# Performance work log

Hardware: AMD Instinct MI355X
Metric: run time of the kernel (lower is better)

## Reference

```python
import math
import jax, jax.numpy as jnp
from jax import lax
import numpy as np


D_MODEL = 2048
BATCH = 4
SEQ = 8192
DEPTH = 2

META = 16
CHUNK = 128
PAD = CHUNK - META
QBLK = 128
NEG = -1e30
EPS = 1e-6
MIX_WIDTH = D_MODEL // 2

SSD_HEAD_DIM = 64
SSD_INNER = MIX_WIDTH
SSD_HEADS = SSD_INNER // SSD_HEAD_DIM
SSD_GROUPS = 2
SSD_STATE = 128
CONV_W = 4
SSD_CONV_CH = SSD_INNER + 2 * SSD_GROUPS * SSD_STATE

ML_HEADS = 4
ML_V = MIX_WIDTH // ML_HEADS
ML_QK = ML_V // 2
ML_WIDTH = ML_HEADS * ML_V

DA_HEADS = 8
DA_V = MIX_WIDTH // DA_HEADS
DA_QK = DA_V // 2
DA_WIDTH = DA_HEADS * DA_V
ROT_DIM = DA_QK // 4
ROPE_THETA = 500000.0

PEER_HEADS = 8
PEER_TOPK = 16
N_KEYS = 128
N_EXPERTS = N_KEYS * N_KEYS
PK_HALF = 128
PEER_BLOCK = 128

IN_SIZES = (SSD_INNER, SSD_CONV_CH, SSD_HEADS,
            ML_HEADS * ML_QK, ML_HEADS * ML_QK, ML_WIDTH, ML_HEADS, ML_HEADS, ML_WIDTH,
            DA_HEADS * 2 * DA_QK, DA_HEADS * 2 * DA_QK, DA_WIDTH,
            3 * D_MODEL)
N_IN = sum(IN_SIZES)


def rms_norm(x, w):
    xf = x.astype(jnp.float32)
    y = xf * lax.rsqrt(jnp.mean(xf * xf, axis=-1, keepdims=True) + EPS)
    return (y * w.astype(jnp.float32)).astype(x.dtype)


def pad_front(t, value=0.0):
    widths = [(0, 0), (PAD, 0)] + [(0, 0)] * (t.ndim - 2)
    return jnp.pad(t, widths, constant_values=value)


def rope_tables(pos):
    inv_freq = ROPE_THETA ** (-jnp.arange(0, ROT_DIM, 2, dtype=jnp.float32) / ROT_DIM)
    ang = pos.astype(jnp.float32)[..., None] * inv_freq
    return jnp.cos(ang), jnp.sin(ang)


def apply_partial_rope(t, cos, sin):
    tf = t.astype(jnp.float32)
    c = cos[:, :, None, None, :]
    s = sin[:, :, None, None, :]
    t1 = tf[..., :ROT_DIM // 2]
    t2 = tf[..., ROT_DIM // 2:ROT_DIM]
    out = jnp.concatenate([t1 * c - t2 * s, t2 * c + t1 * s, tf[..., ROT_DIM:]], axis=-1)
    return out.astype(t.dtype)


def causal_depthwise_conv(x, w, bias):
    y = lax.conv_general_dilated(x, w[:, None, :].astype(x.dtype), window_strides=(1,),
                                 padding=[(CONV_W - 1, 0)],
                                 dimension_numbers=('NWC', 'WIO', 'NWC'),
                                 feature_group_count=x.shape[-1])
    return y + bias.astype(x.dtype)


def ssd_chunked(x, log_a, bmat, cmat):
    b, lp, nh, p = x.shape
    g, n = bmat.shape[2], bmat.shape[3]
    e = nh // g
    c = lp // CHUNK
    x = x.reshape(b, c, CHUNK, g, e, p)
    bmat = bmat.reshape(b, c, CHUNK, g, n)
    cmat = cmat.reshape(b, c, CHUNK, g, n)
    a_cs = jnp.cumsum(log_a.reshape(b, c, CHUNK, g, e).transpose(0, 3, 4, 1, 2), axis=-1)
    causal = jnp.tril(jnp.ones((CHUNK, CHUNK), dtype=bool))
    decay = jnp.exp(jnp.where(causal, a_cs[..., :, None] - a_cs[..., None, :], -jnp.inf))
    cb = jnp.einsum('bclgn,bcsgn->bgcls', cmat, bmat)
    y_diag = jnp.einsum('bgecls,bcsgep->bclgep', cb[:, :, None] * decay, x)
    to_end = jnp.exp(a_cs[..., -1:] - a_cs)
    states = jnp.einsum('bclgn,bgecl,bclgep->cbgepn', bmat, to_end, x)
    chunk_decay = jnp.exp(a_cs[..., -1]).transpose(3, 0, 1, 2)

    def step(carry, inp):
        st, dec = inp
        return carry * dec[..., None, None] + st, carry

    init = jnp.zeros(states.shape[1:], states.dtype)
    _, prev = lax.scan(step, init, (states, chunk_decay))
    y_off = jnp.einsum('bclgn,cbgepn,bgecl->bclgep', cmat, prev, jnp.exp(a_cs))
    return (y_diag + y_off).reshape(b, lp, nh, p)


def mlstm_chunked(q, k, v, i_pre, log_f):
    b, lp, h, dk = q.shape
    dv = v.shape[-1]
    c = lp // CHUNK
    q = q.reshape(b, c, CHUNK, h, dk)
    k = k.reshape(b, c, CHUNK, h, dk)
    v = v.reshape(b, c, CHUNK, h, dv)
    i_pre = i_pre.reshape(b, c, CHUNK, h).transpose(0, 3, 1, 2)
    log_f = log_f.reshape(b, c, CHUNK, h).transpose(0, 3, 1, 2)
    f_cs = jnp.cumsum(log_f, axis=-1)
    f_tot = f_cs[..., -1]
    causal = jnp.tril(jnp.ones((CHUNK, CHUNK), dtype=bool))
    log_d = jnp.where(causal, f_cs[..., :, None] - f_cs[..., None, :] + i_pre[..., None, :], -jnp.inf)
    log_w = f_tot[..., None] - f_cs + i_pre
    m_loc = jnp.max(log_w, axis=-1)
    w = jnp.exp(log_w - m_loc[..., None])
    c_loc = jnp.einsum('bhcs,bcshv,bcshk->cbhvk', w, v, k)
    n_loc = jnp.einsum('bhcs,bcshk->cbhk', w, k)

    def step(carry, inp):
        c_prev, n_prev, m_prev = carry
        c_l, n_l, m_l, f_t = inp
        m_new = jnp.maximum(f_t + m_prev, m_l)
        s_prev = jnp.exp(f_t + m_prev - m_new)
        s_loc = jnp.exp(m_l - m_new)
        c_new = s_prev[..., None, None] * c_prev + s_loc[..., None, None] * c_l
        n_new = s_prev[..., None] * n_prev + s_loc[..., None] * n_l
        return (c_new, n_new, m_new), (c_prev, n_prev, m_prev)

    init = (jnp.zeros(c_loc.shape[1:], c_loc.dtype), jnp.zeros(n_loc.shape[1:], n_loc.dtype),
            jnp.full((b, h), NEG, jnp.float32))
    _, (c_prev, n_prev, m_prev) = lax.scan(
        step, init, (c_loc, n_loc, m_loc.transpose(2, 0, 1), f_tot.transpose(2, 0, 1)))
    log_inter = f_cs + m_prev.transpose(1, 2, 0)[..., None]
    m_t = jnp.maximum(jnp.max(log_d, axis=-1), log_inter)
    s = jnp.einsum('bclhk,bcshk->bhcls', q, k) * jnp.exp(log_d - m_t[..., None])
    inter = jnp.exp(log_inter - m_t)
    num = (jnp.einsum('bhcls,bcshv->bclhv', s, v)
           + jnp.einsum('bclhk,cbhvk->bclhv', q, c_prev) * inter.transpose(0, 2, 3, 1)[..., None])
    den = jnp.sum(s, axis=-1) + jnp.einsum('bclhk,cbhk->bhcl', q, n_prev) * inter
    den = jnp.maximum(jnp.abs(den), jnp.exp(-m_t)).transpose(0, 2, 3, 1)
    return (num / den[..., None]).reshape(b, lp, h, dv)


def diff_attention(q, k, v, lam):
    b, lp, h, _, dk = q.shape
    nblk = lp // QBLK
    q_blocks = q.reshape(b, nblk, QBLK, h, 2, dk).swapaxes(0, 1)
    key_pos = jnp.arange(lp)
    scale = dk ** -0.5

    def one_block(args):
        q_blk, blk = args
        q_pos = blk * QBLK + jnp.arange(QBLK)
        s = jnp.einsum('bqhmd,bkhmd->bhmqk', q_blk, k).astype(jnp.float32) * scale
        allowed = (key_pos[None, :] <= q_pos[:, None]) & (key_pos[None, :] >= PAD)
        p = jax.nn.softmax(jnp.where(allowed, s, NEG), axis=-1)
        a = p[:, :, 0] - lam * p[:, :, 1]
        return jnp.einsum('bhqk,bkhd->bqhd', a.astype(v.dtype), v)

    o = lax.map(one_block, (q_blocks, jnp.arange(nblk)))
    return o.swapaxes(0, 1).reshape(b, lp, h, -1)


def hybrid_mixer(h, cos, sin, lam_init, w_in, conv_w, conv_b, dt_bias, a_log, d_skip, ssd_norm_w,
                 i_bias, f_bias, ml_norm_w, lq1, lk1, lq2, lk2, diff_norm_w,
                 w_bs, w_bm, w_bd, w_out):
    b, L, _ = h.shape
    f32 = jnp.float32
    proj = h @ w_in
    (z, xbc, dt_raw, mq, mk, mv, mi, mf, mo, aq, ak, av, gates) = jnp.split(
        proj, np.cumsum(IN_SIZES)[:-1].tolist(), axis=-1)

    xbc = jax.nn.silu(causal_depthwise_conv(xbc, conv_w, conv_b))
    xs, bm, cm = jnp.split(xbc, [SSD_INNER, SSD_INNER + SSD_GROUPS * SSD_STATE], axis=-1)
    xs = xs.reshape(b, L, SSD_HEADS, SSD_HEAD_DIM)
    bm = bm.reshape(b, L, SSD_GROUPS, SSD_STATE)
    cm = cm.reshape(b, L, SSD_GROUPS, SSD_STATE)
    dt = jax.nn.softplus(dt_raw.astype(f32) + dt_bias.astype(f32))
    log_a = dt * -jnp.exp(a_log.astype(f32))
    y = ssd_chunked(pad_front(xs * dt[..., None]), pad_front(log_a), pad_front(bm), pad_front(cm))[:, PAD:]
    y = y + d_skip.astype(f32)[:, None] * xs
    y_ssd = rms_norm(y.reshape(b, L, SSD_INNER) * jax.nn.silu(z.astype(f32)), ssd_norm_w).astype(h.dtype)

    q = mq.reshape(b, L, ML_HEADS, ML_QK)
    k = mk.reshape(b, L, ML_HEADS, ML_QK) * ML_QK ** -0.5
    v = mv.reshape(b, L, ML_HEADS, ML_V)
    i_pre = mi.astype(f32) + i_bias.astype(f32)
    log_f = jax.nn.log_sigmoid(mf.astype(f32) + f_bias.astype(f32))
    ht = mlstm_chunked(pad_front(q), pad_front(k), pad_front(v), pad_front(i_pre, NEG), pad_front(log_f))[:, PAD:]
    ht = rms_norm(ht, ml_norm_w.reshape(ML_HEADS, ML_V))
    y_ml = (jax.nn.sigmoid(mo.astype(f32)) * ht.reshape(b, L, ML_WIDTH)).astype(h.dtype)

    qa = apply_partial_rope(aq.reshape(b, L, DA_HEADS, 2, DA_QK), cos, sin)
    ka = apply_partial_rope(ak.reshape(b, L, DA_HEADS, 2, DA_QK), cos, sin)
    va = av.reshape(b, L, DA_HEADS, DA_V)
    lam = (jnp.exp(jnp.sum(lq1.astype(f32) * lk1.astype(f32)))
           - jnp.exp(jnp.sum(lq2.astype(f32) * lk2.astype(f32))) + lam_init)
    o = diff_attention(pad_front(qa), pad_front(ka), pad_front(va), lam)[:, PAD:]
    y_da = (rms_norm(o, diff_norm_w) * (1.0 - lam_init)).reshape(b, L, DA_WIDTH).astype(h.dtype)

    g_s, g_m, g_d = jnp.split(jax.nn.sigmoid(gates), 3, axis=-1)
    merged = g_s * (y_ssd @ w_bs) + g_m * (y_ml @ w_bm) + g_d * (y_da @ w_bd)
    return merged @ w_out


def peer_ffn(h, w_q, sub_keys, u_tab, v_tab):
    b, L, d = h.shape
    q = (h @ w_q).reshape(b, L, PEER_HEADS, 2, PK_HALF)
    s = jnp.einsum('blhmd,mhnd->blhmn', q, sub_keys).astype(jnp.float32)
    top_s, top_i = lax.top_k(s, PEER_TOPK)
    cand_s = (top_s[..., 0, :, None] + top_s[..., 1, None, :]).reshape(b, L, PEER_HEADS, PEER_TOPK * PEER_TOPK)
    cand_i = (top_i[..., 0, :, None] * N_KEYS + top_i[..., 1, None, :]).reshape(b, L, PEER_HEADS, PEER_TOPK * PEER_TOPK)
    best_s, best_pos = lax.top_k(cand_s, PEER_TOPK)
    idx = jnp.take_along_axis(cand_i, best_pos, axis=-1)
    gate = jax.nn.softmax(best_s, axis=-1).astype(h.dtype)
    n_tok = b * L
    n_pad = (-n_tok) % PEER_BLOCK
# ... rest of the reference not shown
```

## Files before the change

kernel.hip:

```cpp
#include <hip/hip_runtime.h>
#include <cstdio>
#include <cstdint>

#ifndef MK_N_LAUNCHES
#define MK_N_LAUNCHES 1
#endif

constexpr int NB = 4, SEQ = 8192, DM = 2048, META = 16, PADR = 112;
constexpr int TPB = SEQ + META + PADR;
constexpr int TP = NB * TPB;
constexpr int N_IN = 14872;
constexpr int NA_COLS = 35 * 256;
constexpr int NG_COLS = 6144;
constexpr float EPS = 1e-6f;
constexpr int NEXP = 16384;
constexpr int DEPTH = 2;
constexpr float PEER_USCALE = 64.f, PEER_VSCALE = 16.f;

constexpr size_t MiB = 1u << 20;
constexpr size_t WS_CTL = 0, CTL_ZERO_BYTES = 1 * MiB;
constexpr size_t WS_ROPE = 1 * MiB;
constexpr size_t WS_HMETA = 3 * MiB + 256 * 1024;
constexpr size_t WS_RSTD = 3 * MiB + 768 * 1024;
constexpr size_t WS_SMALL = 4 * MiB;
// ... 12 lines not shown
constexpr size_t WS_Z = 365 * MiB;
constexpr size_t WS_MO = 430 * MiB;
constexpr size_t WS_AQ = 495 * MiB;
constexpr size_t WS_MV = 560 * MiB;
constexpr size_t WS_OVL = 625 * MiB;
constexpr size_t WS_XBC = WS_OVL;
constexpr size_t WS_MQ = WS_XBC + (size_t)TP * 1536 * 2;
constexpr size_t WS_MK = WS_MQ + (size_t)TP * 512 * 2;
constexpr size_t WS_AK = WS_MK + (size_t)TP * 512 * 2;
constexpr size_t WS_AV = WS_AK + (size_t)TP * 1024 * 2;
constexpr size_t WS_VT = WS_AV + (size_t)TP * 1024 * 2;
constexpr size_t WS_GATES = WS_OVL;
constexpr size_t WS_SCORES = WS_OVL;
constexpr size_t WS_Y = WS_Z;
constexpr size_t WS_PK = WS_OVL;
constexpr size_t WS_H8 = WS_AQ;
constexpr size_t WS_QP = WS_Z;
constexpr size_t WS_IDX = WS_OVL + 390 * MiB;
constexpr size_t WS_GATE = WS_IDX + (size_t)TP * 128 * 4;
constexpr size_t WS_XCB = WS_VT + (size_t)TP * 1024 * 2;
constexpr size_t WS_XCX = WS_GATE + (size_t)TP * 128 * 4;
constexpr size_t WS_END = WS_XCX + (size_t)TP * 1024 * 2;
static_assert(WS_XCB + (size_t)TP * 512 * 2 <= WS_OVL + 390 * MiB, "overlay");
static_assert(WS_END <= 1168891328ull, "workspace budget (sum of the inputs)");

constexpr int CW_TMO = 0;
constexpr int CW_BAR = 4096;
constexpr int CW_QUEUE = 8192;

constexpr int LDS_BYTES = 163840;
constexpr int LDSCTL_OFF = LDS_BYTES - 512, MISC_OFF = LDSCTL_OFF + 64;
// ... 22 lines not shown
    return v;
}
DI float sigmoidf_(float x) { return __builtin_amdgcn_rcpf(1.f + __builtin_amdgcn_exp2f(-1.4426950408889634f * x)); }
DI float siluf_(float x) { return x * sigmoidf_(x); }
DI unsigned pk4f8(float a, float b, float c, float d) { int pk = __builtin_amdgcn_cvt_pk_fp8_f32(a, b, 0, false); pk = __builtin_amdgcn_cvt_pk_fp8_f32(c, d, pk, true); return (unsigned)pk; }
typedef __bf16 bf16x32v __attribute__((ext_vector_type(32)));
typedef unsigned u32x6v __attribute__((ext_vector_type(6)));
DI unsigned fp6enc(float x) {
    const unsigned ux = __builtin_bit_cast(unsigned, x);
    const float a = fminf(__builtin_fabsf(x), 7.5f);
    unsigned u = __builtin_bit_cast(unsigned, a); u += 0x7FFFFu + ((u >> 20) & 1u);
    const unsigned cn = (u >> 20) - (126u << 3);
    const unsigned cs = (unsigned)__builtin_rintf(a * 8.f);
    return ((ux >> 31) << 5) | (a < 1.f ? cs : cn);
}
constexpr float PEER_HS = 8.f, PEER_LO = 32.f;
constexpr float G8_ASCALE = 16.f, G8_BSCALE = 1024.f;

namespace pg8 {
#define PG8_LAS __attribute__((address_space(3)))
typedef unsigned short bf16_t;
typedef short bf16x8 __attribute__((ext_vector_type(8)));
typedef float f32x4 __attribute__((ext_vector_type(4)));
typedef unsigned u32x4 __attribute__((ext_vector_type(4)));
typedef int i32x4 __attribute__((ext_vector_type(4)));
constexpr int BM = 256, BK = 64, HALF = 128, HTB = HALF * BK * 2, STAGE_BYTES = 8 * HTB, NXCD = 8, WGM = 6;

__host__ __device__ __forceinline__ int lds_byte(int r, int c) { const int st = (r >> 4) * 2 + (c >> 5), rr = r & 15, cc = c & 31, ob = rr * 64 + cc * 2; return st * 1024 + (ob ^ (((ob >> 9) & 1) << 5)); }
__host__ __device__ __forceinline__ void stage_rc(int b, int& R, int& C) { const int st = b / 1024, sb = b % 1024, swz = sb ^ (((sb >> 9) & 1) << 5); R = (st >> 1) * 16 + swz / 64; C = (st & 1) * 32 + (swz % 64) / 2; }
__host__ __device__ __forceinline__ int perm32(int rho) { const int n = rho >> 4, i = rho & 15; return 8 * (i >> 2) + 4 * n + (i & 3); }

// ... 262 lines not shown
        transpose_item(p.peer_wq + (size_t)layer * DM * DM, DM, DM, WTQ, CmOff{0}, nullptr, scr, r / (DM / 32), r % (DM / 32), F.lane);
    }
    {
        bf16* SKP = (bf16*)(F.ws + WS_SKP);
        const float* sk = p.sub_keys + (size_t)layer * 2 * 8 * 128 * 128;
        const int gt = F.bid * 512 + F.tid, NT = F.G * 512;
        for (int it = gt; it < 2048 * 256 / 8; it += NT) {
            const int n = it >> 5, k0 = (it & 31) * 8, h = n >> 8, m = (n >> 7) & 1, key = n & 127;
            v4u o = (v4u){0u, 0u, 0u, 0u};
            if ((k0 >> 7) == m) { const float* s = sk + (((size_t)m * 8 + h) * 128 + key) * 128 + (k0 & 127);
                const f32x4 a = *(const f32x4*)s, b = *(const f32x4*)(s + 4);
                o.x = pk2(a.x, a.y); o.y = pk2(a.z, a.w); o.z = pk2(b.x, b.y); o.w = pk2(b.z, b.w); }
            *(v4u*)(SKP + (size_t)n * 256 + k0) = o;
        }
    }
    {
        const float* su = p.peer_u + (size_t)layer * NEXP * DM;
        unsigned* PU = (unsigned*)(F.ws + WS_PU);
        const size_t gt = (size_t)F.bid * 512 + F.tid, NT = (size_t)F.G * 512, n32 = (size_t)NEXP * DM / 32;
        for (size_t it = gt; it < n32; it += NT) {
            const float* s_ = su + it * 32; bf16x32v bv;
#pragma unroll
            for (int j = 0; j < 8; ++j) { const f32x4 a = __builtin_nontemporal_load((const f32x4*)(s_ + 4 * j)) * PEER_USCALE;
                bv[4 * j] = (__bf16)a.x; bv[4 * j + 1] = (__bf16)a.y; bv[4 * j + 2] = (__bf16)a.z; bv[4 * j + 3] = (__bf16)a.w; }
            const u32x6v o = __builtin_amdgcn_cvt_scalef32_pk32_fp6_bf16(bv, 1.0f);
            unsigned* d = PU + it * 6; *(v2u*)d = (v2u){o[0], o[1]}; *(v2u*)(d + 2) = (v2u){o[2], o[3]}; *(v2u*)(d + 4) = (v2u){o[4], o[5]};
        }
    }
    {
        const float* sv = p.peer_v + (size_t)layer * NEXP * DM;
        v2u* VS = (v2u*)(F.ws + WS_PV);
        constexpr int TROW = 2056;
        __syncthreads();
        for (int tl = F.bid; tl < NEXP / 64; tl += F.G) {
            const int e0 = 64 * tl;
            for (int it = 0; it < 64; ++it) { const int idx = F.tid + 512 * it, row = idx >> 9, c4 = idx & 511;
                const f32x4 a = __builtin_nontemporal_load((const f32x4*)(sv + (size_t)(e0 + row) * DM + 4 * c4)) * PEER_VSCALE;
                int pk = __builtin_amdgcn_cvt_pk_fp8_f32(a.x, a.y, 0, false); pk = __builtin_amdgcn_cvt_pk_fp8_f32(a.z, a.w, pk, true);
                *(LAS unsigned*)(F.lds + row * TROW + 4 * c4) = (unsigned)pk; }
            __syncthreads();
            for (int it = 0; it < 32; ++it) { const int idx = F.tid + 512 * it, sl = idx >> 6, e = idx & 63;
                VS[(size_t)sl * NEXP + e0 + e] = *(const LAS v2u*)(F.lds + e * TROW + 8 * sl); }
            __syncthreads();
        }
    }
}

DI void ph_norm(Frame& F, const float* w, bool init_from_x, bool add_y = false, bool w8 = false, bool wx = false) {
    const Params& p = F.p;
    bf16* U = (bf16*)(F.ws + WS_U);
    const int gw = F.bid * NWAVES + F.wave, NGW = F.G * NWAVES;
    for (int r = gw; r < TP; r += NGW) {
        v4u* o = (v4u*)(U + (size_t)r * DM) + F.lane;
        v2u* o8 = (v2u*)(F.ws + WS_U8 + (size_t)r * DM) + F.lane;
        float* h = hrow(p, F.ws, r);
        if (!h) {
#pragma unroll
            for (int j = 0; j < 4; ++j) { o[64 * j] = (v4u){0u, 0u, 0u, 0u}; if (w8) o8[64 * j] = (v2u){0u, 0u}; }
            continue;
        }
        const float* src = h;
        if (init_from_x) { const int b = r / TPB, q = r - b * TPB; src = (q >= 128) ? p.x + ((size_t)b * SEQ + (q - 128)) * DM : p.meta + (size_t)(q - PADR) * DM; }
        f32x4 v[8]; float s = 0.f;
// ... 4 lines not shown
            for (int j = 0; j < 4; ++j) { const v4u t = *(const v4u*)(yr + 512 * j + 8 * F.lane); v[2 * j] = v[2 * j] + (f32x4){bflo(t.x), bfhi(t.x), bflo(t.y), bfhi(t.y)}; v[2 * j + 1] = v[2 * j + 1] + (f32x4){bflo(t.z), bfhi(t.z), bflo(t.w), bfhi(t.w)}; } }
#pragma unroll
        for (int j = 0; j < 8; ++j) s += (v[j].x * v[j].x + v[j].y * v[j].y) + (v[j].z * v[j].z + v[j].w * v[j].w);
        if (init_from_x || add_y) {
#pragma unroll
            for (int j = 0; j < 4; ++j) { *(f32x4*)(h + 512 * j + 8 * F.lane) = v[2 * j]; *(f32x4*)(h + 512 * j + 8 * F.lane + 4) = v[2 * j + 1]; }
        }
        const float rstd = rsqrtf(wave_sum(s) * (1.f / DM) + EPS);
#pragma unroll
        for (int j = 0; j < 4; ++j) {
            const f32x4 w0 = *(const f32x4*)(w + 512 * j + 8 * F.lane), w1 = *(const f32x4*)(w + 512 * j + 8 * F.lane + 4);
            const f32x4 a = v[2 * j] * rstd * w0, b = v[2 * j + 1] * rstd * w1;
            v4u q; q.x = pk2(a.x, a.y); q.y = pk2(a.z, a.w); q.z = pk2(b.x, b.y); q.w = pk2(b.z, b.w);
            o[64 * j] = q;
            if (w8) { const f32x4 a8 = a * G8_ASCALE, b8 = b * G8_ASCALE; o8[64 * j] = (v2u){pk4f8(a8.x, a8.y, a8.z, a8.w), pk4f8(b8.x, b8.y, b8.z, b8.w)}; }
            if (wx) {
                const f32x4 ah = a * PEER_HS, bh = b * PEER_HS; const unsigned h0 = pk4f8(ah.x, ah.y, ah.z, ah.w), h1 = pk4f8(bh.x, bh.y, bh.z, bh.w);
                const f32x2_t a0 = __builtin_amdgcn_cvt_pk_f32_fp8((int)h0, false), a1 = __builtin_amdgcn_cvt_pk_f32_fp8((int)h0, true), a2 = __builtin_amdgcn_cvt_pk_f32_fp8((int)h1, false), a3 = __builtin_amdgcn_cvt_pk_f32_fp8((int)h1, true);
                const unsigned l0 = pk4f8((ah.x - a0.x) * PEER_LO, (ah.y - a0.y) * PEER_LO, (ah.z - a1.x) * PEER_LO, (ah.w - a1.y) * PEER_LO), l1 = pk4f8((bh.x - a2.x) * PEER_LO, (bh.y - a2.y) * PEER_LO, (bh.z - a3.x) * PEER_LO, (bh.w - a3.y) * PEER_LO);
                unsigned char* x8 = F.ws + WS_H8 + (size_t)r * 4096 + 512 * j + 8 * F.lane; *(v2u*)x8 = (v2u){h0, h1}; *(v2u*)(x8 + 2048) = (v2u){l0, l1}; }
        }
    }
}

DI void ph_final(Frame& F) {
    const Params& p = F.p;
    const int gw = F.bid * NWAVES + F.wave, NGW = F.G * NWAVES;
    for (int r = gw; r < NB * SEQ; r += NGW) {
        float* h = p.out + (size_t)r * DM;
        const bf16* yr = (const bf16*)(F.ws + WS_Y) + ((size_t)(r / SEQ) * TPB + 128 + (r % SEQ)) * DM;
        f32x4 v[8]; float s = 0.f;
#pragma unroll
        for (int j = 0; j < 4; ++j) { const v4u t = *(const v4u*)(yr + 512 * j + 8 * F.lane); v[2 * j] = *(const f32x4*)(h + 512 * j + 8 * F.lane) + (f32x4){bflo(t.x), bfhi(t.x), bflo(t.y), bfhi(t.y)}; v[2 * j + 1] = *(const f32x4*)(h + 512 * j + 8 * F.lane + 4) + (f32x4){bflo(t.z), bfhi(t.z), bflo(t.w), bfhi(t.w)}; }
#pragma unroll
        for (int j = 0; j < 8; ++j) s += (v[j].x * v[j].x + v[j].y * v[j].y) + (v[j].z * v[j].z + v[j].w * v[j].w);
// ... 609 lines not shown
#pragma unroll
            for (int j = 0; j < 16; ++j) { e0 = (pi == j) ? ka[j] : e0; e1 = (pj == j) ? kb[j] : e1; }
            eo[k] = (int)((127u - (e0 & 127u)) * 128u + (127u - (e1 & 127u))); ge[k] = __expf(key2f(bt[k] & ~255u) - s0); sum += ge[k];
        }
        const float inv = 1.f / sum;
        int* ip = IDX + (size_t)r * 128 + h * 16; float* gp = GT + (size_t)r * 128 + h * 16;
#pragma unroll
        for (int k = 0; k < 16; k += 4) { *(int4*)(ip + k) = make_int4(eo[k], eo[k + 1], eo[k + 2], eo[k + 3]); *(f32x4*)(gp + k) = (f32x4){ge[k] * inv, ge[k + 1] * inv, ge[k + 2] * inv, ge[k + 3] * inv}; }
    }
}

typedef float f32x2v __attribute__((ext_vector_type(2)));
DI float gelu_exact(float x) { return 0.5f * x * (1.f + erff(x * 0.70710678118654752f)); }
typedef int i32x8v __attribute__((ext_vector_type(8)));
typedef int i32x6v __attribute__((ext_vector_type(6)));
DI void ph_peer_u(Frame& F) {
    const Params& p = F.p;
    const unsigned char* PU = (const unsigned char*)(F.ws + WS_PU);
    const int* IDX = (const int*)(F.ws + WS_IDX); const float* GT = (const float*)(F.ws + WS_GATE);
    const int lane = F.lane;
    const int part = F.bid & 7, np = (F.G - part + 7) >> 3, wi = (F.bid >> 3) * NWAVES + F.wave, nwp = np * NWAVES;
    const __amdgpu_buffer_rsrc_t pur = __builtin_amdgcn_make_buffer_rsrc((void*)PU, 0, 0x7fffffff, 0x00020000);
    constexpr int SETB = 4352;
    LAS unsigned char* hl = F.lds + F.wave * (2 * SETB + 2048);
    LAS unsigned char* zz = hl + 2 * SETB;
    *(LAS v4u*)(zz + 32 * lane) = (v4u){0u, 0u, 0u, 0u}; *(LAS v4u*)(zz + 32 * lane + 16) = (v4u){0u, 0u, 0u, 0u};
    const LAS unsigned char *aL, *aU; int oL, oU;
    { const int i = lane & 15, g = lane >> 4, G = i >> 2, ca = i & 3; const LAS unsigned char* hp = hl + 64 * ca + 16 * (g & 1);
      const bool vl = G == (g >> 1), vu = G == 2 + (g >> 1);
      aL = vl ? hp : zz; aU = vu ? hp : zz; oL = vl ? 1 : 0; oU = vu ? 1 : 0; }
    int r = wi; while (r < TP && (r % TPB) < PADR) r += nwp;
    if (r >= TP) return;
    int i0 = 0, i1 = 0; float g0 = 0.f, g1 = 0.f; v4u hrow[4];
#define PU_FETCH(rr) do { int l_ = lane; asm volatile("" : "+v"(l_)); i0 = IDX[(size_t)(rr) * 128 + l_]; i1 = IDX[(size_t)(rr) * 128 + 64 + l_]; g0 = GT[(size_t)(rr) * 128 + l_]; g1 = GT[(size_t)(rr) * 128 + 64 + l_]; \
        const unsigned char* x8 = F.ws + WS_H8 + (size_t)(rr) * 4096 + 32 * l_; hrow[0] = *(const v4u*)x8; hrow[1] = *(const v4u*)(x8 + 16); hrow[2] = *(const v4u*)(x8 + 2048); hrow[3] = *(const v4u*)(x8 + 2064); } while (0)
#define PU_STAGE(st) do { int l_ = lane; asm volatile("" : "+v"(l_)); LAS unsigned char* sb_ = hl + (st) * SETB; LAS int* ce_ = (LAS int*)(sb_ + 4096); \
        *(LAS v4u*)(sb_ + 32 * l_) = hrow[0]; *(LAS v4u*)(sb_ + 32 * l_ + 16) = hrow[1]; *(LAS v4u*)(sb_ + 2048 + 32 * l_) = hrow[2]; *(LAS v4u*)(sb_ + 2048 + 32 * l_ + 16) = hrow[3]; \
        int n0_[8], nn_[8]; const int q0 = i0 & 7, q1 = i1 & 7; int ps0 = 0, ps1 = 0; \
        _Pragma("unroll") for (int k = 0; k < 8; ++k) { const unsigned long long b0 = __ballot(q0 == k), b1 = __ballot(q1 == k); n0_[k] = __popcll(b0); nn_[k] = n0_[k] + __popcll(b1); \
            const int m0_ = __builtin_amdgcn_mbcnt_hi((unsigned)(b0 >> 32), __builtin_amdgcn_mbcnt_lo((unsigned)b0, 0u)), m1_ = n0_[k] + __builtin_amdgcn_mbcnt_hi((unsigned)(b1 >> 32), __builtin_amdgcn_mbcnt_lo((unsigned)b1, 0u)); \
            ps0 = (q0 == k) ? m0_ : ps0; ps1 = (q1 == k) ? m1_ : ps1; } \
        int ovb[8], dfb = 0, df = 0, mycnt = 0; { int o = 0, d = 0; \
        _Pragma("unroll") for (int k = 0; k < 8; ++k) { ovb[k] = o; o += nn_[k] > 16 ? nn_[k] - 16 : 0; const int dk = nn_[k] < 16 ? 16 - nn_[k] : 0; if (k == part) { dfb = d; df = dk; mycnt = nn_[k] < 16 ? nn_[k] : 16; } d += dk; } } \
        int ob0 = 0, ob1 = 0; \
        _Pragma("unroll") for (int k = 0; k < 8; ++k) { ob0 = (q0 == k) ? ovb[k] : ob0; ob1 = (q1 == k) ? ovb[k] : ob1; } \
        { int lp = -1; if (q0 == part && ps0 < 16) lp = ps0; else if (ps0 >= 16) { const int gi = ob0 + ps0 - 16 - dfb; if (gi >= 0 && gi < df) lp = mycnt + gi; } \
          if (lp >= 0) { ce_[lp] = i0; ce_[16 + lp] = l_; ((LAS float*)ce_)[32 + lp] = g0; } } \
        { int lp = -1; if (q1 == part && ps1 < 16) lp = ps1; else if (ps1 >= 16) { const int gi = ob1 + ps1 - 16 - dfb; if (gi >= 0 && gi < df) lp = mycnt + gi; } \
          if (lp >= 0) { ce_[lp] = i1; ce_[16 + lp] = 64 + l_; ((LAS float*)ce_)[32 + lp] = g1; } } } while (0)
#define PU_OFF(st, dst) do { int l_ = lane; asm volatile("" : "+v"(l_)); dst = (unsigned)((const LAS int*)(hl + (st) * SETB + 4096))[l_ >> 2] * 1536u + 48u * (unsigned)(l_ & 3); } while (0)
#define PU_LOAD(buf, off_, half) do { _Pragma("unroll") for (int p4 = 0; p4 < 4; ++p4) _Pragma("unroll") for (int c = 0; c < 3; ++c) buf[p4][c] = __builtin_amdgcn_raw_buffer_load_b128(pur, (off_) + 16 * c, 192 * (4 * (half) + p4), 0); } while (0)
#define PU_A(lo_, up_, o) __builtin_shufflevector(__builtin_bit_cast(pg8::i32x4, *(const LAS v4u*)((lo_) + (o))), __builtin_bit_cast(pg8::i32x4, *(const LAS v4u*)((up_) + (o))), 0, 1, 2, 3, 4, 5, 6, 7)
#define PU_MMA(buf, half) do { _Pragma("unroll") for (int p4 = 0; p4 < 4; ++p4) _Pragma("unroll") for (int t = 0; t < 2; ++t) { const int o_ = 256 * (4 * (half) + p4) + 32 * t; \
            const i32x8v ah = PU_A(aL + oL * sofs, aU + oU * sofs, o_), al = PU_A(aL + oL * (sofs + 2048), aU + oU * (sofs + 2048), o_); \
            const i32x6v uf = t == 0 ? __builtin_shufflevector(__builtin_bit_cast(pg8::i32x4, buf[p4][0]), __builtin_bit_cast(pg8::i32x4, buf[p4][1]), 0, 1, 2, 3, 4, 5) \
                                     : __builtin_shufflevector(__builtin_bit_cast(pg8::i32x4, buf[p4][1]), __builtin_bit_cast(pg8::i32x4, buf[p4][2]), 2, 3, 4, 5, 6, 7); \
            asm volatile("s_nop 1\n\tv_mfma_f32_16x16x128_f8f6f4 %0, %1, %2, %0 blgp:2" : "+v"(ach) : "v"(ah), "v"(uf)); \
            asm volatile("v_mfma_f32_16x16x128_f8f6f4 %0, %1, %2, %0 blgp:2" : "+v"(acl) : "v"(al), "v"(uf)); } } while (0)
    v4u ua[4][3], ub[4][3]; unsigned offc, offn = 0u; int st = 0;
    PU_FETCH(r); PU_STAGE(0); PU_OFF(0, offc); PU_LOAD(ua, offc, 0);
    int rn = r + nwp; while (rn < TP && (rn % TPB) < PADR) rn += nwp;
    if (rn < TP) PU_FETCH(rn);
    for (;;) {
        const int sofs = st * SETB; const bool more = rn < TP;
        PU_LOAD(ub, offc, 1);
        if (more) { PU_STAGE(st ^ 1); PU_OFF(st ^ 1, offn); }
        f32x4 ach = (f32x4){0.f, 0.f, 0.f, 0.f}, acl = (f32x4){0.f, 0.f, 0.f, 0.f};
        PU_MMA(ua, 0);
        if (more) PU_LOAD(ua, offn, 0);
        PU_MMA(ub, 1);
        int rnn = rn + nwp; while (rnn < TP && (rnn % TPB) < PADR) rnn += nwp;
        if (more && rnn < TP) PU_FETCH(rnn);
        asm volatile("s_nop 7\n\ts_nop 7\n\ts_nop 7" : "+v"(ach), "+v"(acl));
        { int ln = lane; asm volatile("" : "+v"(ln)); const int cq = ln & 3, idx = ln >> 2;
          const f32x4 v = ach + acl * (1.f / PEER_LO);
          float d = cq == 0 ? v.x : cq == 1 ? v.y : cq == 2 ? v.z : v.w;
          d += __shfl_xor(d, 1); d += __shfl_xor(d, 2);
          if (cq == 0) { const LAS int* ce_ = (const LAS int*)(hl + sofs + 4096); const int e = ce_[idx], slot = ce_[16 + idx]; const float g = ((const LAS float*)ce_)[32 + idx];
              constexpr float DS = 1.f / (PEER_HS * PEER_USCALE); const int b = r / TPB, q = r - b * TPB;
              int* PK = (int*)(F.ws + WS_PK); const int di = b * (SEQ + META) + (q - PADR); int* pb = PK + ((size_t)(di >> 6) * 32 * 64 + (di & 63)) * 4;
              pb[(size_t)(slot >> 2) * 256 + (slot & 3)] = (e << 16) | (int)f2bf(g * gelu_exact(d * DS)); } }
        if (!more) break;
        r = rn; rn = rnn; st ^= 1; offc = offn;
    }
#undef PU_FETCH
#undef PU_STAGE
#undef PU_OFF
#undef PU_LOAD
#undef PU_A
#undef PU_MMA
}
DI void ph_peer_v(Frame& F, int layer) {
    const Params& p = F.p;
    const int* PK = (const int*)(F.ws + WS_PK);
    LAS v2u* VL = (LAS v2u*)F.lds;
    constexpr int NREAL = NB * (SEQ + META);
    for (int s0 = F.bid; s0 < DM / 8; s0 += F.G) {
        const int sl = (s0 & 7) * 32 + (s0 >> 3);
        const int dcol = 8 * sl;
        { const v4u* src = (const v4u*)(F.ws + WS_PV) + (size_t)sl * (NEXP / 2);
#pragma unroll 4
          for (int i = F.tid; i < NEXP / 2; i += 512) ((LAS v4u*)VL)[i] = src[i]; }
        __syncthreads();
        for (int i = F.wave * 64 + F.lane; i < NREAL; i += 512) {
            const int b = i / (SEQ + META), q = i - b * (SEQ + META); const int r = b * TPB + PADR + q;
// ... 48 lines not shown
        EpiGates E{(unsigned char*)(ws + WS_GATES)};
        pg8::gemm_phase<EpiGates, pg8::StaticOrder, true>(F.lds, g, S, E);
    } SEAM(base + 4);
    if (IN(base + 5)) {
        { Frame F = fresh(F0); unsigned char* ws = F.ws; pg8::StaticOrder S; S.init(TP, DM, F.G, F.bid);
          pg8::Gemm g{(const bf16*)(ws + WS_Z), (const bf16*)(ws + WS_WTB), TP, DM, 1024, 1024, 1024, 0};
          EpiMerge<0> E{(const unsigned char*)(ws + WS_GATES), (bf16*)(ws + WS_U), (const float*)(ws + WS_RSTD)}; pg8::gemm_phase<EpiMerge<0>, pg8::StaticOrder>(F.lds, g, S, E); }
        asm volatile("s_waitcnt vmcnt(0)" ::: "memory"); __syncthreads();
        { Frame F = fresh(F0); unsigned char* ws = F.ws; pg8::StaticOrder S; S.init(TP, DM, F.G, F.bid);
          pg8::Gemm g{(const bf16*)(ws + WS_MO), (const bf16*)(ws + WS_WTB) + (size_t)DM * 1024, TP, DM, 1024, 1024, 1024, 0};
          EpiMerge<1> E{(const unsigned char*)(ws + WS_GATES), (bf16*)(ws + WS_U), nullptr}; pg8::gemm_phase<EpiMerge<1>, pg8::StaticOrder>(F.lds, g, S, E); }
        asm volatile("s_waitcnt vmcnt(0)" ::: "memory"); __syncthreads();
        { Frame F = fresh(F0); unsigned char* ws = F.ws; pg8::StaticOrder S; S.init(TP, DM, F.G, F.bid);
          pg8::Gemm g{(const bf16*)(ws + WS_AQ), (const bf16*)(ws + WS_WTB) + (size_t)2 * DM * 1024, TP, DM, 1024, 1024, 1024, 0};
          EpiMerge<2> E{(const unsigned char*)(ws + WS_GATES), (bf16*)(ws + WS_U), nullptr}; pg8::gemm_phase<EpiMerge<2>, pg8::StaticOrder>(F.lds, g, S, E); }
    } SEAM(base + 5);
    if (IN(base + 6)) { Frame F = fresh(F0); unsigned char* ws = F.ws;
        pg8::Gemm g{(const bf16*)(ws + WS_U), (const bf16*)(ws + WS_WTO), TP, DM, DM, DM, DM, 0}; pg8::StaticOrder S; S.init(TP, DM, F.G, F.bid);
        EpiResid E{prm, ws}; pg8::gemm_phase<EpiResid, pg8::StaticOrder>(F.lds, g, S, E);
    } SEAM(base + 6);
    if (IN(base + 7)) { Frame F = fresh(F0); ph_norm(F, prm.ffn_norm_w + layer * DM, false, false, false, true); } SEAM(base + 7);
    if (IN(base + 8)) { Frame F = fresh(F0); unsigned char* ws = F.ws;
        pg8::Gemm g{(const bf16*)(ws + WS_U), (const bf16*)(ws + WS_WTQ), TP, DM, DM, DM, DM, 0}; pg8::StaticOrder S; S.init(TP, DM, F.G, F.bid);
        EpiBf16 E{(bf16*)(ws + WS_QP), DM}; pg8::gemm_phase<EpiBf16, pg8::StaticOrder>(F.lds, g, S, E);
    } SEAM(base + 8);
    if (IN(base + 9)) { Frame F = fresh(F0); unsigned char* ws = F.ws;
        pg8::Gemm g{(const bf16*)(ws + WS_QP), (const bf16*)(ws + WS_SKP), TP, DM, 256, DM, 256, 256}; pg8::StaticOrder S; S.init(TP, DM, F.G, F.bid);
        EpiBf16 E{(bf16*)(ws + WS_SCORES), DM}; pg8::gemm_phase<EpiBf16, pg8::StaticOrder>(F.lds, g, S, E);
    } SEAM(base + 9);
    if (IN(base + 10)) { Frame F = fresh(F0); ph_topk(F); } SEAM(base + 10);
    if (IN(base + 11)) { Frame F = fresh(F0); ph_peer_u(F); } SEAM(base + 11);
    if (IN(base + 12)) { Frame F = fresh(F0); ph_peer_v(F, layer); } SEAM(base + 12);
}

__global__ void __launch_bounds__(NWAVES * 64, 2) fwd_kernel(Params prm) {
    extern __shared__ __attribute__((aligned(16))) unsigned char lds_raw[];
// ... 49 lines not shown
```

Baseline: 12.12 ms.

## Move PEER table conversion into merge phase and simplify peer_u gathering

The fp6 conversion of peer_u and the fp8 transpose of peer_v move out of the weight-prep phase into a dynamic, atomic work-queue phase at the end of the branch-merge stage. This lets the conversion fill idle blocks. The ffn norm no longer writes split hi/lo fp8 activations to a workspace buffer. ph_peer_u now recomputes them from the bf16 normed rows, and its double-buffered software pipeline with cross-partition load balancing is replaced by a simpler per-row loop over only the experts owned by the partition. The trade is less pipelining and possible load imbalance across partitions in exchange for less memory traffic and better overlap of the table conversion.

```diff
diff --git a/kernel.hip b/kernel.hip
--- a/kernel.hip
+++ b/kernel.hip
@@ -50,7 +50,6 @@
 constexpr size_t WS_SCORES = WS_OVL;
 constexpr size_t WS_Y = WS_Z;
 constexpr size_t WS_PK = WS_OVL;
-constexpr size_t WS_H8 = WS_AQ;
 constexpr size_t WS_QP = WS_Z;
 constexpr size_t WS_IDX = WS_OVL + 390 * MiB;
 constexpr size_t WS_GATE = WS_IDX + (size_t)TP * 128 * 4;
@@ -103,7 +102,6 @@
     const unsigned cs = (unsigned)__builtin_rintf(a * 8.f);
     return ((ux >> 31) << 5) | (a < 1.f ? cs : cn);
 }
-constexpr float PEER_HS = 8.f, PEER_LO = 32.f;
 constexpr float G8_ASCALE = 16.f, G8_BSCALE = 1024.f;
 
 namespace pg8 {
@@ -396,26 +394,23 @@
             *(v4u*)(SKP + (size_t)n * 256 + k0) = o;
         }
     }
-    {
-        const float* su = p.peer_u + (size_t)layer * NEXP * DM;
-        unsigned* PU = (unsigned*)(F.ws + WS_PU);
-        const size_t gt = (size_t)F.bid * 512 + F.tid, NT = (size_t)F.G * 512, n32 = (size_t)NEXP * DM / 32;
-        for (size_t it = gt; it < n32; it += NT) {
-            const float* s_ = su + it * 32; bf16x32v bv;
-#pragma unroll
-            for (int j = 0; j < 8; ++j) { const f32x4 a = __builtin_nontemporal_load((const f32x4*)(s_ + 4 * j)) * PEER_USCALE;
-                bv[4 * j] = (__bf16)a.x; bv[4 * j + 1] = (__bf16)a.y; bv[4 * j + 2] = (__bf16)a.z; bv[4 * j + 3] = (__bf16)a.w; }
-            const u32x6v o = __builtin_amdgcn_cvt_scalef32_pk32_fp6_bf16(bv, 1.0f);
-            unsigned* d = PU + it * 6; *(v2u*)d = (v2u){o[0], o[1]}; *(v2u*)(d + 2) = (v2u){o[2], o[3]}; *(v2u*)(d + 4) = (v2u){o[4], o[5]};
-        }
-    }
-    {
-        const float* sv = p.peer_v + (size_t)layer * NEXP * DM;
-        v2u* VS = (v2u*)(F.ws + WS_PV);
-        constexpr int TROW = 2056;
+}
+
+DI void ph_tables_dyn(Frame& F, int layer) {
+    const Params& p = F.p;
+    gu32* head = (gu32*)(p.ws + WS_CTL) + CW_QUEUE + 64 * layer + 32;
+    volatile LAS unsigned* slot = (volatile LAS unsigned*)(F.lds + MISC_OFF + 64);
+    const float* su = p.peer_u + (size_t)layer * NEXP * DM; unsigned* PU = (unsigned*)(F.ws + WS_PU);
+    const float* sv = p.peer_v + (size_t)layer * NEXP * DM; v2u* VS = (v2u*)(F.ws + WS_PV);
+    constexpr int TROW = 2056;
+    for (;;) {
         __syncthreads();
-        for (int tl = F.bid; tl < NEXP / 64; tl += F.G) {
-            const int e0 = 64 * tl;
+        if (F.tid == 0) slot[0] = __hip_atomic_fetch_add(head, 1u, RLX_AGENT);
+        __syncthreads();
+        const int item = (int)__builtin_amdgcn_readfirstlane(slot[0]);
+        if (item >= 512) break;
+        if (item < 256) {
+            const int e0 = 64 * item;
             for (int it = 0; it < 64; ++it) { const int idx = F.tid + 512 * it, row = idx >> 9, c4 = idx & 511;
                 const f32x4 a = __builtin_nontemporal_load((const f32x4*)(sv + (size_t)(e0 + row) * DM + 4 * c4)) * PEER_VSCALE;
                 int pk = __builtin_amdgcn_cvt_pk_fp8_f32(a.x, a.y, 0, false); pk = __builtin_amdgcn_cvt_pk_fp8_f32(a.z, a.w, pk, true);
@@ -423,12 +418,19 @@
             __syncthreads();
             for (int it = 0; it < 32; ++it) { const int idx = F.tid + 512 * it, sl = idx >> 6, e = idx & 63;
                 VS[(size_t)sl * NEXP + e0 + e] = *(const LAS v2u*)(F.lds + e * TROW + 8 * sl); }
-            __syncthreads();
-        }
-    }
-}
-
-DI void ph_norm(Frame& F, const float* w, bool init_from_x, bool add_y = false, bool w8 = false, bool wx = false) {
+        } else {
+            for (int k = 0; k < 8; ++k) { const size_t it = (size_t)(item - 256) * 4096 + k * 512 + F.tid;
+                const float* s_ = su + it * 32; bf16x32v bv;
+#pragma unroll
+                for (int j = 0; j < 8; ++j) { const f32x4 a = __builtin_nontemporal_load((const f32x4*)(s_ + 4 * j)) * PEER_USCALE;
+                    bv[4 * j] = (__bf16)a.x; bv[4 * j + 1] = (__bf16)a.y; bv[4 * j + 2] = (__bf16)a.z; bv[4 * j + 3] = (__bf16)a.w; }
+                const u32x6v o = __builtin_amdgcn_cvt_scalef32_pk32_fp6_bf16(bv, 1.0f);
+                unsigned* d = PU + it * 6; *(v2u*)d = (v2u){o[0], o[1]}; *(v2u*)(d + 2) = (v2u){o[2], o[3]}; *(v2u*)(d + 4) = (v2u){o[4], o[5]}; }
+        }
+    }
+}
+
+DI void ph_norm(Frame& F, const float* w, bool init_from_x, bool add_y = false, bool w8 = false) {
     const Params& p = F.p;
     bf16* U = (bf16*)(F.ws + WS_U);
     const int gw = F.bid * NWAVES + F.wave, NGW = F.G * NWAVES;
@@ -463,11 +465,6 @@
             v4u q; q.x = pk2(a.x, a.y); q.y = pk2(a.z, a.w); q.z = pk2(b.x, b.y); q.w = pk2(b.z, b.w);
             o[64 * j] = q;
             if (w8) { const f32x4 a8 = a * G8_ASCALE, b8 = b * G8_ASCALE; o8[64 * j] = (v2u){pk4f8(a8.x, a8.y, a8.z, a8.w), pk4f8(b8.x, b8.y, b8.z, b8.w)}; }
-            if (wx) {
-                const f32x4 ah = a * PEER_HS, bh = b * PEER_HS; const unsigned h0 = pk4f8(ah.x, ah.y, ah.z, ah.w), h1 = pk4f8(bh.x, bh.y, bh.z, bh.w);
-                const f32x2_t a0 = __builtin_amdgcn_cvt_pk_f32_fp8((int)h0, false), a1 = __builtin_amdgcn_cvt_pk_f32_fp8((int)h0, true), a2 = __builtin_amdgcn_cvt_pk_f32_fp8((int)h1, false), a3 = __builtin_amdgcn_cvt_pk_f32_fp8((int)h1, true);
-                const unsigned l0 = pk4f8((ah.x - a0.x) * PEER_LO, (ah.y - a0.y) * PEER_LO, (ah.z - a1.x) * PEER_LO, (ah.w - a1.y) * PEER_LO), l1 = pk4f8((bh.x - a2.x) * PEER_LO, (bh.y - a2.y) * PEER_LO, (bh.z - a3.x) * PEER_LO, (bh.w - a3.y) * PEER_LO);
-                unsigned char* x8 = F.ws + WS_H8 + (size_t)r * 4096 + 512 * j + 8 * F.lane; *(v2u*)x8 = (v2u){h0, h1}; *(v2u*)(x8 + 2048) = (v2u){l0, l1}; }
         }
     }
 }
@@ -1107,81 +1104,76 @@
 DI float gelu_exact(float x) { return 0.5f * x * (1.f + erff(x * 0.70710678118654752f)); }
 typedef int i32x8v __attribute__((ext_vector_type(8)));
 typedef int i32x6v __attribute__((ext_vector_type(6)));
+constexpr float PEER_HS = 8.f, PEER_LO = 32.f;
 DI void ph_peer_u(Frame& F) {
     const Params& p = F.p;
-    const unsigned char* PU = (const unsigned char*)(F.ws + WS_PU);
+    const bf16* U2 = (const bf16*)(F.ws + WS_U); const unsigned char* PU = (const unsigned char*)(F.ws + WS_PU);
     const int* IDX = (const int*)(F.ws + WS_IDX); const float* GT = (const float*)(F.ws + WS_GATE);
     const int lane = F.lane;
     const int part = F.bid & 7, np = (F.G - part + 7) >> 3, wi = (F.bid >> 3) * NWAVES + F.wave, nwp = np * NWAVES;
     const __amdgpu_buffer_rsrc_t pur = __builtin_amdgcn_make_buffer_rsrc((void*)PU, 0, 0x7fffffff, 0x00020000);
-    constexpr int SETB = 4352;
-    LAS unsigned char* hl = F.lds + F.wave * (2 * SETB + 2048);
-    LAS unsigned char* zz = hl + 2 * SETB;
-    *(LAS v4u*)(zz + 32 * lane) = (v4u){0u, 0u, 0u, 0u}; *(LAS v4u*)(zz + 32 * lane + 16) = (v4u){0u, 0u, 0u, 0u};
-    const LAS unsigned char *aL, *aU; int oL, oU;
-    { const int i = lane & 15, g = lane >> 4, G = i >> 2, ca = i & 3; const LAS unsigned char* hp = hl + 64 * ca + 16 * (g & 1);
+    LAS unsigned char* hl = F.lds + F.wave * 7168;
+    LAS int* ce = (LAS int*)(hl + 6144); LAS int* cs = ce + 128;
+    *(LAS v4u*)(hl + 4096 + 32 * lane) = (v4u){0u, 0u, 0u, 0u}; *(LAS v4u*)(hl + 4096 + 32 * lane + 16) = (v4u){0u, 0u, 0u, 0u};
+    const LAS unsigned char *aLH, *aUH, *aLL, *aUL;
+    { const int i = lane & 15, g = lane >> 4, G = i >> 2, ca = i & 3; const LAS unsigned char* hp = hl + 64 * ca + 16 * (g & 1); const LAS unsigned char* z = hl + 4096;
       const bool vl = G == (g >> 1), vu = G == 2 + (g >> 1);
-      aL = vl ? hp : zz; aU = vu ? hp : zz; oL = vl ? 1 : 0; oU = vu ? 1 : 0; }
+      aLH = vl ? hp : z; aLL = vl ? hp + 2048 : z; aUH = vu ? hp : z; aUL = vu ? hp + 2048 : z; }
     int r = wi; while (r < TP && (r % TPB) < PADR) r += nwp;
-    if (r >= TP) return;
-    int i0 = 0, i1 = 0; float g0 = 0.f, g1 = 0.f; v4u hrow[4];
-#define PU_FETCH(rr) do { int l_ = lane; asm volatile("" : "+v"(l_)); i0 = IDX[(size_t)(rr) * 128 + l_]; i1 = IDX[(size_t)(rr) * 128 + 64 + l_]; g0 = GT[(size_t)(rr) * 128 + l_]; g1 = GT[(size_t)(rr) * 128 + 64 + l_]; \
-        const unsigned char* x8 = F.ws + WS_H8 + (size_t)(rr) * 4096 + 32 * l_; hrow[0] = *(const v4u*)x8; hrow[1] = *(const v4u*)(x8 + 16); hrow[2] = *(const v4u*)(x8 + 2048); hrow[3] = *(const v4u*)(x8 + 2064); } while (0)
-#define PU_STAGE(st) do { int l_ = lane; asm volatile("" : "+v"(l_)); LAS unsigned char* sb_ = hl + (st) * SETB; LAS int* ce_ = (LAS int*)(sb_ + 4096); \
-        *(LAS v4u*)(sb_ + 32 * l_) = hrow[0]; *(LAS v4u*)(sb_ + 32 * l_ + 16) = hrow[1]; *(LAS v4u*)(sb_ + 2048 + 32 * l_) = hrow[2]; *(LAS v4u*)(sb_ + 2048 + 32 * l_ + 16) = hrow[3]; \
-        int n0_[8], nn_[8]; const int q0 = i0 & 7, q1 = i1 & 7; int ps0 = 0, ps1 = 0; \
-        _Pragma("unroll") for (int k = 0; k < 8; ++k) { const unsigned long long b0 = __ballot(q0 == k), b1 = __ballot(q1 == k); n0_[k] = __popcll(b0); nn_[k] = n0_[k] + __popcll(b1); \
-            const int m0_ = __builtin_amdgcn_mbcnt_hi((unsigned)(b0 >> 32), __builtin_amdgcn_mbcnt_lo((unsigned)b0, 0u)), m1_ = n0_[k] + __builtin_amdgcn_mbcnt_hi((unsigned)(b1 >> 32), __builtin_amdgcn_mbcnt_lo((unsigned)b1, 0u)); \
-            ps0 = (q0 == k) ? m0_ : ps0; ps1 = (q1 == k) ? m1_ : ps1; } \
-        int ovb[8], dfb = 0, df = 0, mycnt = 0; { int o = 0, d = 0; \
-        _Pragma("unroll") for (int k = 0; k < 8; ++k) { ovb[k] = o; o += nn_[k] > 16 ? nn_[k] - 16 : 0; const int dk = nn_[k] < 16 ? 16 - nn_[k] : 0; if (k == part) { dfb = d; df = dk; mycnt = nn_[k] < 16 ? nn_[k] : 16; } d += dk; } } \
-        int ob0 = 0, ob1 = 0; \
-        _Pragma("unroll") for (int k = 0; k < 8; ++k) { ob0 = (q0 == k) ? ovb[k] : ob0; ob1 = (q1 == k) ? ovb[k] : ob1; } \
-        { int lp = -1; if (q0 == part && ps0 < 16) lp = ps0; else if (ps0 >= 16) { const int gi = ob0 + ps0 - 16 - dfb; if (gi >= 0 && gi < df) lp = mycnt + gi; } \
-          if (lp >= 0) { ce_[lp] = i0; ce_[16 + lp] = l_; ((LAS float*)ce_)[32 + lp] = g0; } } \
-        { int lp = -1; if (q1 == part && ps1 < 16) lp = ps1; else if (ps1 >= 16) { const int gi = ob1 + ps1 - 16 - dfb; if (gi >= 0 && gi < df) lp = mycnt + gi; } \
-          if (lp >= 0) { ce_[lp] = i1; ce_[16 + lp] = 64 + l_; ((LAS float*)ce_)[32 + lp] = g1; } } } while (0)
-#define PU_OFF(st, dst) do { int l_ = lane; asm volatile("" : "+v"(l_)); dst = (unsigned)((const LAS int*)(hl + (st) * SETB + 4096))[l_ >> 2] * 1536u + 48u * (unsigned)(l_ & 3); } while (0)
-#define PU_LOAD(buf, off_, half) do { _Pragma("unroll") for (int p4 = 0; p4 < 4; ++p4) _Pragma("unroll") for (int c = 0; c < 3; ++c) buf[p4][c] = __builtin_amdgcn_raw_buffer_load_b128(pur, (off_) + 16 * c, 192 * (4 * (half) + p4), 0); } while (0)
+    while (r < TP) {
+        int ln = lane; asm volatile("" : "+v"(ln));
+        const int b = r / TPB, q = r - b * TPB;
+        const int i0 = IDX[(size_t)r * 128 + ln], i1 = IDX[(size_t)r * 128 + 64 + ln];
+        {
+            v4u hi[2], lo[2];
+#pragma unroll
+            for (int c = 0; c < 4; ++c) { const v4u t = *(const v4u*)(U2 + (size_t)r * DM + 32 * ln + 8 * c);
+                const float f0 = bflo(t.x) * PEER_HS, f1 = bfhi(t.x) * PEER_HS, f2 = bflo(t.y) * PEER_HS, f3 = bfhi(t.y) * PEER_HS, f4 = bflo(t.z) * PEER_HS, f5 = bfhi(t.z) * PEER_HS, f6 = bflo(t.w) * PEER_HS, f7 = bfhi(t.w) * PEER_HS;
+                const unsigned h0 = pk4f8(f0, f1, f2, f3), h1 = pk4f8(f4, f5, f6, f7);
+                const f32x2v a0 = __builtin_amdgcn_cvt_pk_f32_fp8((int)h0, false), a1 = __builtin_amdgcn_cvt_pk_f32_fp8((int)h0, true), a2 = __builtin_amdgcn_cvt_pk_f32_fp8((int)h1, false), a3 = __builtin_amdgcn_cvt_pk_f32_fp8((int)h1, true);
+                const unsigned l0 = pk4f8((f0 - a0.x) * PEER_LO, (f1 - a0.y) * PEER_LO, (f2 - a1.x) * PEER_LO, (f3 - a1.y) * PEER_LO), l1 = pk4f8((f4 - a2.x) * PEER_LO, (f5 - a2.y) * PEER_LO, (f6 - a3.x) * PEER_LO, (f7 - a3.y) * PEER_LO);
+                hi[c >> 1][(c & 1) * 2] = h0; hi[c >> 1][(c & 1) * 2 + 1] = h1; lo[c >> 1][(c & 1) * 2] = l0; lo[c >> 1][(c & 1) * 2 + 1] = l1; }
+            *(LAS v4u*)(hl + 32 * ln) = hi[0]; *(LAS v4u*)(hl + 32 * ln + 16) = hi[1]; *(LAS v4u*)(hl + 2048 + 32 * ln) = lo[0]; *(LAS v4u*)(hl + 2048 + 32 * ln + 16) = lo[1];
+        }
+        const bool m0 = (i0 & 7) == part, m1 = (i1 & 7) == part;
+        const unsigned long long b0 = __ballot(m0), b1 = __ballot(m1);
+        const int n0 = __popcll(b0), n = n0 + __popcll(b1);
+        { const int p0 = __builtin_amdgcn_mbcnt_hi((unsigned)(b0 >> 32), __builtin_amdgcn_mbcnt_lo((unsigned)b0, 0u)), p1 = n0 + __builtin_amdgcn_mbcnt_hi((unsigned)(b1 >> 32), __builtin_amdgcn_mbcnt_lo((unsigned)b1, 0u));
+          if (m0) { ce[p0] = i0; cs[p0] = ln; } if (m1) { ce[p1] = i1; cs[p1] = 64 + ln; } }
+        const int cq = ln & 3;
+        for (int blk = 0; 16 * blk < n; ++blk) {
+            const int idx = 16 * blk + (ln >> 2); const bool valid = idx < n; const int idc = valid ? idx : n - 1;
+            const int e = ce[idc];
+            const unsigned off = (unsigned)e * 1536u + 48u * (unsigned)cq;
+            v4u ub[8][3];
+#pragma unroll
+            for (int pp = 0; pp < 8; ++pp)
+#pragma unroll
+                for (int c = 0; c < 3; ++c) ub[pp][c] = __builtin_amdgcn_raw_buffer_load_b128(pur, off + 16 * c, 192 * pp, 0);
+            f32x4 ach = (f32x4){0.f, 0.f, 0.f, 0.f}, acl = (f32x4){0.f, 0.f, 0.f, 0.f};
 #define PU_A(lo_, up_, o) __builtin_shufflevector(__builtin_bit_cast(pg8::i32x4, *(const LAS v4u*)((lo_) + (o))), __builtin_bit_cast(pg8::i32x4, *(const LAS v4u*)((up_) + (o))), 0, 1, 2, 3, 4, 5, 6, 7)
-#define PU_MMA(buf, half) do { _Pragma("unroll") for (int p4 = 0; p4 < 4; ++p4) _Pragma("unroll") for (int t = 0; t < 2; ++t) { const int o_ = 256 * (4 * (half) + p4) + 32 * t; \
-            const i32x8v ah = PU_A(aL + oL * sofs, aU + oU * sofs, o_), al = PU_A(aL + oL * (sofs + 2048), aU + oU * (sofs + 2048), o_); \
-            const i32x6v uf = t == 0 ? __builtin_shufflevector(__builtin_bit_cast(pg8::i32x4, buf[p4][0]), __builtin_bit_cast(pg8::i32x4, buf[p4][1]), 0, 1, 2, 3, 4, 5) \
-                                     : __builtin_shufflevector(__builtin_bit_cast(pg8::i32x4, buf[p4][1]), __builtin_bit_cast(pg8::i32x4, buf[p4][2]), 2, 3, 4, 5, 6, 7); \
-            asm volatile("s_nop 1\n\tv_mfma_f32_16x16x128_f8f6f4 %0, %1, %2, %0 blgp:2" : "+v"(ach) : "v"(ah), "v"(uf)); \
-            asm volatile("v_mfma_f32_16x16x128_f8f6f4 %0, %1, %2, %0 blgp:2" : "+v"(acl) : "v"(al), "v"(uf)); } } while (0)
-    v4u ua[4][3], ub[4][3]; unsigned offc, offn = 0u; int st = 0;
-    PU_FETCH(r); PU_STAGE(0); PU_OFF(0, offc); PU_LOAD(ua, offc, 0);
-    int rn = r + nwp; while (rn < TP && (rn % TPB) < PADR) rn += nwp;
-    if (rn < TP) PU_FETCH(rn);
-    for (;;) {
-        const int sofs = st * SETB; const bool more = rn < TP;
-        PU_LOAD(ub, offc, 1);
-        if (more) { PU_STAGE(st ^ 1); PU_OFF(st ^ 1, offn); }
-        f32x4 ach = (f32x4){0.f, 0.f, 0.f, 0.f}, acl = (f32x4){0.f, 0.f, 0.f, 0.f};
-        PU_MMA(ua, 0);
-        if (more) PU_LOAD(ua, offn, 0);
-        PU_MMA(ub, 1);
-        int rnn = rn + nwp; while (rnn < TP && (rnn % TPB) < PADR) rnn += nwp;
-        if (more && rnn < TP) PU_FETCH(rnn);
-        asm volatile("s_nop 7\n\ts_nop 7\n\ts_nop 7" : "+v"(ach), "+v"(acl));
-        { int ln = lane; asm volatile("" : "+v"(ln)); const int cq = ln & 3, idx = ln >> 2;
-          const f32x4 v = ach + acl * (1.f / PEER_LO);
-          float d = cq == 0 ? v.x : cq == 1 ? v.y : cq == 2 ? v.z : v.w;
-          d += __shfl_xor(d, 1); d += __shfl_xor(d, 2);
-          if (cq == 0) { const LAS int* ce_ = (const LAS int*)(hl + sofs + 4096); const int e = ce_[idx], slot = ce_[16 + idx]; const float g = ((const LAS float*)ce_)[32 + idx];
-              constexpr float DS = 1.f / (PEER_HS * PEER_USCALE); const int b = r / TPB, q = r - b * TPB;
-              int* PK = (int*)(F.ws + WS_PK); const int di = b * (SEQ + META) + (q - PADR); int* pb = PK + ((size_t)(di >> 6) * 32 * 64 + (di & 63)) * 4;
-              pb[(size_t)(slot >> 2) * 256 + (slot & 3)] = (e << 16) | (int)f2bf(g * gelu_exact(d * DS)); } }
-        if (!more) break;
-        r = rn; rn = rnn; st ^= 1; offc = offn;
-    }
-#undef PU_FETCH
-#undef PU_STAGE
-#undef PU_OFF
-#undef PU_LOAD
+#pragma unroll
+            for (int pp = 0; pp < 8; ++pp)
+#pragma unroll
+                for (int t = 0; t < 2; ++t) { const i32x8v ah = PU_A(aLH, aUH, 256 * pp + 32 * t), al = PU_A(aLL, aUL, 256 * pp + 32 * t);
+                    const i32x6v uf = t == 0 ? __builtin_shufflevector(__builtin_bit_cast(pg8::i32x4, ub[pp][0]), __builtin_bit_cast(pg8::i32x4, ub[pp][1]), 0, 1, 2, 3, 4, 5)
+                                             : __builtin_shufflevector(__builtin_bit_cast(pg8::i32x4, ub[pp][1]), __builtin_bit_cast(pg8::i32x4, ub[pp][2]), 2, 3, 4, 5, 6, 7);
+                    asm volatile("s_nop 1\n\tv_mfma_f32_16x16x128_f8f6f4 %0, %1, %2, %0 blgp:2" : "+v"(ach) : "v"(ah), "v"(uf));
+                    asm volatile("v_mfma_f32_16x16x128_f8f6f4 %0, %1, %2, %0 blgp:2" : "+v"(acl) : "v"(al), "v"(uf)); }
 #undef PU_A
-#undef PU_MMA
+            asm volatile("s_nop 7\n\ts_nop 7\n\ts_nop 7" : "+v"(ach), "+v"(acl));
+            const f32x4 v = ach + acl * (1.f / PEER_LO);
+            float d = cq == 0 ? v.x : cq == 1 ? v.y : cq == 2 ? v.z : v.w;
+            d += __shfl_xor(d, 1); d += __shfl_xor(d, 2);
+            if (valid && cq == 0) {
+                const int slot = cs[idc]; const float g = GT[(size_t)r * 128 + slot];
+                constexpr float DS = 1.f / (PEER_HS * PEER_USCALE);
+                int* PK = (int*)(F.ws + WS_PK); const int di = b * (SEQ + META) + (q - PADR); int* pb = PK + ((size_t)(di >> 6) * 32 * 64 + (di & 63)) * 4;
+                pb[(size_t)(slot >> 2) * 256 + (slot & 3)] = (e << 16) | (int)f2bf(g * gelu_exact(d * DS));
+            }
+        }
+        r += nwp; while (r < TP && (r % TPB) < PADR) r += nwp;
+    }
 }
 DI void ph_peer_v(Frame& F, int layer) {
     const Params& p = F.p;
@@ -1260,12 +1252,13 @@
         { Frame F = fresh(F0); unsigned char* ws = F.ws; pg8::StaticOrder S; S.init(TP, DM, F.G, F.bid);
           pg8::Gemm g{(const bf16*)(ws + WS_AQ), (const bf16*)(ws + WS_WTB) + (size_t)2 * DM * 1024, TP, DM, 1024, 1024, 1024, 0};
           EpiMerge<2> E{(const unsigned char*)(ws + WS_GATES), (bf16*)(ws + WS_U), nullptr}; pg8::gemm_phase<EpiMerge<2>, pg8::StaticOrder>(F.lds, g, S, E); }
+        { Frame F = fresh(F0); ph_tables_dyn(F, layer); }
     } SEAM(base + 5);
     if (IN(base + 6)) { Frame F = fresh(F0); unsigned char* ws = F.ws;
         pg8::Gemm g{(const bf16*)(ws + WS_U), (const bf16*)(ws + WS_WTO), TP, DM, DM, DM, DM, 0}; pg8::StaticOrder S; S.init(TP, DM, F.G, F.bid);
         EpiResid E{prm, ws}; pg8::gemm_phase<EpiResid, pg8::StaticOrder>(F.lds, g, S, E);
     } SEAM(base + 6);
-    if (IN(base + 7)) { Frame F = fresh(F0); ph_norm(F, prm.ffn_norm_w + layer * DM, false, false, false, true); } SEAM(base + 7);
+    if (IN(base + 7)) { Frame F = fresh(F0); ph_norm(F, prm.ffn_norm_w + layer * DM, false); } SEAM(base + 7);
     if (IN(base + 8)) { Frame F = fresh(F0); unsigned char* ws = F.ws;
         pg8::Gemm g{(const bf16*)(ws + WS_U), (const bf16*)(ws + WS_WTQ), TP, DM, DM, DM, DM, 0}; pg8::StaticOrder S; S.init(TP, DM, F.G, F.bid);
         EpiBf16 E{(bf16*)(ws + WS_QP), DM}; pg8::gemm_phase<EpiBf16, pg8::StaticOrder>(F.lds, g, S, E);
```

New measurement: 12.08 ms, median of 2. About the same (-0.3%).
